# Kernel tuning notes

Hardware: AMD Instinct MI355X
Metric: run time of the kernel (lower is better)

## Reference

```python
"""Two layers of a chunk-causal hybrid streaming-encoder trunk.

Each layer (Conformer macaron order, adaLN conditioned on c):
  x += 1/2 * gate1 * SwiGLU(mod1(RMSNorm(x)))
  x += gate2 * HybridMixer(mod2(RMSNorm(x)))
  x += 1/2 * gate3 * SwiGLU(mod3(RMSNorm(x)))
  x  = RMSNorm(x)                      (Conformer block-final norm)
HybridMixer: one combined input projection feeding three parallel branches
  A differential attention (QK-norm, shared T5 relative bias, block-causal chunk mask)
  B HGRN2 gated linear recurrence with state expansion and layer-wise forget lower bound
  C GLA linear attention with low-rank data-dependent decay
each branch projected to D_MODEL, merged by per-channel sigmoid gates (Griffin style),
then one output projection.
Inputs: x (BATCH, SEQ, D_MODEL), c (BATCH, D_MODEL), parameters stacked over DEPTH.
Output: (BATCH, SEQ, D_MODEL).
"""
import math
import jax, jax.numpy as jnp
from jax import lax

D_MODEL = 2048
BATCH = 8
SEQ = 4096
DEPTH = 2

CHUNK = 64
Q_BLOCK = 128
MIX_WIDTH = D_MODEL // 2
N_BRANCH = 3
H_A = MIX_WIDTH // 128
DH_A = 64
H_B = MIX_WIDTH // 128
DK_B = MIX_WIDTH // H_B
DV_B = MIX_WIDTH // H_B
H_C = 4
DK_C = MIX_WIDTH // (2 * H_C)
DV_C = MIX_WIDTH // H_C
GLA_GATE_RANK = 16
GLA_GATE_NORM = 16.0
D_FF = 11 * D_MODEL // 4
N_BUCKETS = 32
MAX_DISTANCE = 128
EPS = 1e-6

IN_SIZES = (
    H_A * 2 * DH_A, H_A * 2 * DH_A, H_A * 2 * DH_A,
    H_B * DK_B, H_B * DK_B, H_B * DV_B, H_B * DV_B,
    H_C * DK_C, H_C * DK_C, H_C * DV_C, H_C * DV_C, GLA_GATE_RANK,
    N_BRANCH * D_MODEL,
)
D_IN = sum(IN_SIZES)


def rms_norm(x, gain):
    x32 = x.astype(jnp.float32)
    y = x32 * lax.rsqrt(jnp.mean(x32 * x32, axis=-1, keepdims=True) + EPS)
    return (y * gain.astype(jnp.float32)).astype(x.dtype)


def modulate(x, gain, shift, scale):
    return rms_norm(x, gain) * (1.0 + scale[:, None, :]) + shift[:, None, :]


def swiglu(h, w_gate, w_up, w_down):
    return (jax.nn.silu(h @ w_gate) * (h @ w_up)) @ w_down


def split_cols(u):
    out, idx = [], 0
    for size in IN_SIZES:
        out.append(u[..., idx:idx + size])
        idx += size
    return out


def t5_bucket(rel):
    half = N_BUCKETS // 2
    max_exact = half // 2
    ret = jnp.where(rel > 0, half, 0)
    n = jnp.abs(rel)
    nf = jnp.maximum(n, 1).astype(jnp.float32)
    large = max_exact + (jnp.log(nf / max_exact) / math.log(MAX_DISTANCE / max_exact)
                         * (half - max_exact)).astype(jnp.int32)
    large = jnp.minimum(large, half - 1)
    return ret + jnp.where(n < max_exact, n, large)


def diff_attention(q, k, v, rel_bias, lam, lam_init, out_gain):
    seq = q.shape[1]
    scale = DH_A ** -0.5
    outs = []
    for blk in range(seq // Q_BLOCK):
        q0, end = blk * Q_BLOCK, (blk + 1) * Q_BLOCK
        logits = jnp.einsum('bqhmd,bkhmd->bhmqk', q[:, q0:end], k[:, :end]).astype(jnp.float32) * scale
        qpos = jnp.arange(q0, end)
        kpos = jnp.arange(end)
        bias = rel_bias[t5_bucket(kpos[None, :] - qpos[:, None])].astype(jnp.float32)
        logits = logits + jnp.transpose(bias, (2, 0, 1))[None, :, None]
        visible = (kpos[None, :] // CHUNK) <= (qpos[:, None] // CHUNK)
        probs = jax.nn.softmax(jnp.where(visible, logits, -jnp.inf), axis=-1)
        weights = probs[:, :, 0] - lam * probs[:, :, 1]
        outs.append(jnp.einsum('bhqk,bkhe->bqhe', weights.astype(v.dtype), v[:, :end]))
    o = jnp.concatenate(outs, axis=1)
    return rms_norm(o, out_gain) * (1.0 - lam_init)


def chunk_gated_linear_attention(q, k, v, log_f):
    bsz, seq, heads, dk = q.shape
    dv = v.shape[-1]
    n = seq // CHUNK

    def to_chunks(t):
        return t.astype(jnp.float32).reshape(bsz, n, CHUNK, heads, t.shape[-1]).transpose(1, 0, 3, 2, 4)

    qc, kc, vc, gc = to_chunks(q), to_chunks(k), to_chunks(v), to_chunks(log_f)
    causal = jnp.tril(jnp.ones((CHUNK, CHUNK), dtype=bool))

    def step(state, inp):
        qi, ki, vi, gi = inp
        b = jnp.cumsum(gi, axis=-2)
        diff = b[..., :, None, :] - b[..., None, :, :]
        decay = jnp.exp(jnp.where(causal[:, :, None], diff, -jnp.inf))
        scores = jnp.einsum('bhtd,bhsd,bhtsd->bhts', qi, ki, decay)
        o = jnp.einsum('bhts,bhsv->bhtv', scores, vi) + jnp.einsum('bhtd,bhdv->bhtv', qi * jnp.exp(b), state)
        b_last = b[..., -1:, :]
        state = jnp.exp(b_last[..., 0, :])[..., :, None] * state + jnp.einsum(
            'bhsd,bhsv->bhdv', ki * jnp.exp(b_last - b), vi)
        return state, o

    state0 = jnp.zeros((bsz, heads, dk, dv), jnp.float32)
    _, o = lax.scan(step, state0, (qc, kc, vc, gc))
    return o.transpose(1, 0, 3, 2, 4).reshape(bsz, seq, heads, dv).astype(v.dtype)


def hybrid_mixer(h, lam_init, w_in, qk_gain, lam_vec, diff_gain, rel_bias, lb,
                 hgrn_gain, gla_w_up, gla_b, gla_gain, w_branch, w_out):
    bsz, seq = h.shape[0], h.shape[1]
    u = h @ w_in
    aq, ak, av, bq, bf, bi, bg, cq, ck, cv, cr, cgd, gate_logits = split_cols(u)

    aq = rms_norm(aq.reshape(bsz, seq, H_A, 2, DH_A), qk_gain[0])
    ak = rms_norm(ak.reshape(bsz, seq, H_A, 2, DH_A), qk_gain[1])
    lv = lam_vec.astype(jnp.float32)
    lam = jnp.exp(jnp.sum(lv[0] * lv[1])) - jnp.exp(jnp.sum(lv[2] * lv[3])) + lam_init
    ya = diff_attention(aq, ak, av.reshape(bsz, seq, H_A, 2 * DH_A), rel_bias, lam, lam_init,
                        diff_gain).reshape(bsz, seq, MIX_WIDTH)

    lb_h = lb.reshape(H_B, DK_B)
    zf = bf.reshape(bsz, seq, H_B, DK_B).astype(jnp.float32)
    log_f = jnp.logaddexp(jnp.log(lb_h), jnp.log1p(-lb_h) + jax.nn.log_sigmoid(zf))
    k_b = (1.0 - lb_h) * jax.nn.sigmoid(-zf)
    ob = chunk_gated_linear_attention(bq.reshape(bsz, seq, H_B, DK_B), k_b,
                                      bi.reshape(bsz, seq, H_B, DV_B), log_f)
    yb = rms_norm(ob * jax.nn.sigmoid(bg).reshape(bsz, seq, H_B, DV_B), hgrn_gain).reshape(bsz, seq, MIX_WIDTH)

    log_a = jax.nn.log_sigmoid((cgd @ gla_w_up + gla_b).astype(jnp.float32)) / GLA_GATE_NORM
    oc = chunk_gated_linear_attention(cq.reshape(bsz, seq, H_C, DK_C) * (DK_C ** -0.5),
                                      ck.reshape(bsz, seq, H_C, DK_C),
                                      cv.reshape(bsz, seq, H_C, DV_C),
                                      log_a.reshape(bsz, seq, H_C, DK_C))
    yc = (rms_norm(oc, gla_gain) * jax.nn.silu(cr.reshape(bsz, seq, H_C, DV_C))).reshape(bsz, seq, MIX_WIDTH)

    ys = jnp.stack([ya, yb, yc], axis=2)
    z = jnp.einsum('bsnc,ncd->bsnd', ys, w_branch)
    g = jax.nn.sigmoid(gate_logits.reshape(bsz, seq, N_BRANCH, D_MODEL))
    return jnp.sum(g * z, axis=2) @ w_out


def setup_inputs(seed: int = 0) -> dict:
    key = jax.random.key(seed)
    ks = jax.random.split(key, 20)

    def nrm(k, shape, scale):
        return jax.random.normal(k, shape, jnp.float32) * scale

    return {
        'x': nrm(ks[0], (BATCH, SEQ, D_MODEL), 1.0),
        'c': nrm(ks[1], (BATCH, D_MODEL), 1.0),
        'w_ada': nrm(ks[2], (DEPTH, D_MODEL, 9 * D_MODEL), 0.5 * D_MODEL ** -0.5),
        'b_ada': nrm(ks[3], (DEPTH, 9 * D_MODEL), 0.02),
        'norm_gains': 1.0 + nrm(ks[4], (DEPTH, 4, D_MODEL), 0.02),
        'ffn_w_gate': nrm(ks[5], (DEPTH, 2, D_MODEL, D_FF), D_MODEL ** -0.5),
        'ffn_w_up': nrm(ks[6], (DEPTH, 2, D_MODEL, D_FF), D_MODEL ** -0.5),
        'ffn_w_down': nrm(ks[7], (DEPTH, 2, D_FF, D_MODEL), D_FF ** -0.5),
        'w_in': nrm(ks[8], (DEPTH, D_MODEL, D_IN), D_MODEL ** -0.5),
        'qk_gains': 1.0 + nrm(ks[9], (DEPTH, 2, DH_A), 0.02),
        'diff_lambda': nrm(ks[10], (DEPTH, 4, DH_A), 0.1),
        'diff_out_gain': 1.0 + nrm(ks[11], (DEPTH, 2 * DH_A), 0.02),
        'rel_bias': nrm(ks[12], (N_BUCKETS, H_A), 0.5),
        'hgrn_lb_logits': nrm(ks[13], (DEPTH, H_B * DK_B), 1.0),
        'hgrn_out_gain': 1.0 + nrm(ks[14], (DEPTH, DV_B), 0.02),
        'gla_w_gate_up': nrm(ks[15], (DEPTH, GLA_GATE_RANK, H_C * DK_C), GLA_GATE_RANK ** -0.5),
        'gla_b_gate': nrm(ks[16], (DEPTH, H_C * DK_C), 0.1),
        'gla_out_gain': 1.0 + nrm(ks[17], (DEPTH, DV_C), 0.02),
        'w_branch': nrm(ks[18], (DEPTH, N_BRANCH, MIX_WIDTH, D_MODEL), MIX_WIDTH ** -0.5),
        'w_out': nrm(ks[19], (DEPTH, D_MODEL, D_MODEL), D_MODEL ** -0.5),
    }


def reference(x, c, w_ada, b_ada, norm_gains, ffn_w_gate, ffn_w_up, ffn_w_down, w_in,
              qk_gains, diff_lambda, diff_out_gain, rel_bias, hgrn_lb_logits, hgrn_out_gain,
              gla_w_gate_up, gla_b_gate, gla_out_gain, w_branch, w_out):
    lb_all = jnp.cumsum(jax.nn.softmax(hgrn_lb_logits.astype(jnp.float32), axis=0), axis=0)
    lb_all = lb_all - lb_all[0]
    cond = jax.nn.silu(c)
    bsz = c.shape[0]
    for l in range(DEPTH):
        mod = (cond @ w_ada[l] + b_ada[l]).reshape(bsz, 3, 3, D_MODEL)
        shift, scale, gate = mod[:, :, 0], mod[:, :, 1], mod[:, :, 2]
        lam_init = 0.8 - 0.6 * math.exp(-0.3 * l)

        h = modulate(x, norm_gains[l, 0], shift[:, 0], scale[:, 0])
        x = x + 0.5 * gate[:, 0, None, :] * swiglu(h, ffn_w_gate[l, 0], ffn_w_up[l, 0], ffn_w_down[l, 0])

        h = modulate(x, norm_gains[l, 1], shift[:, 1], scale[:, 1])
        x = x + gate[:, 1, None, :] * hybrid_mixer(
            h, lam_init, w_in[l], qk_gains[l], diff_lambda[l], diff_out_gain[l], rel_bias,
            lb_all[l], hgrn_out_gain[l], gla_w_gate_up[l], gla_b_gate[l], gla_out_gain[l],
            w_branch[l], w_out[l])

        h = modulate(x, norm_gains[l, 2], shift[:, 2], scale[:, 2])
        x = x + 0.5 * gate[:, 2, None, :] * swiglu(h, ffn_w_gate[l, 1], ffn_w_up[l, 1], ffn_w_down[l, 1])

        x = rms_norm(x, norm_gains[l, 3])
    return x
```

## Files before the change

kernel.hip:

```cpp
#include <hip/hip_runtime.h>
#include <cstdio>
#include <cstdint>

#define GAS __attribute__((address_space(1)))
#define LAS __attribute__((address_space(3)))
typedef unsigned short bf16;
typedef short bf16x8 __attribute__((ext_vector_type(8)));
typedef float f32x4 __attribute__((ext_vector_type(4)));
typedef float f32x16 __attribute__((ext_vector_type(16)));
typedef unsigned u32x4 __attribute__((ext_vector_type(4)));
typedef unsigned u32x2 __attribute__((ext_vector_type(2)));
typedef short s16x4 __attribute__((ext_vector_type(4)));
typedef short v4i16_t __attribute__((ext_vector_type(4)));
typedef _Float16 h16x8 __attribute__((ext_vector_type(8)));

constexpr int D = 2048, NBATCH = 8, SEQ = 4096, M = NBATCH * SEQ, FF = 5632, NIN = 16400, NWIN = 16384, MIXW = 1024;
constexpr int MH = M / 2;
constexpr int NMOD = 9 * D;
constexpr float EPS = 1e-6f;
constexpr float LOG2E = 1.4426950408889634f;

constexpr size_t MiB = 1u << 20;
constexpr size_t WS_CTL = 0, CTL_ZERO_BYTES = 1 * MiB;
constexpr size_t WS_MOD = 1 * MiB;
constexpr size_t SZ_WGU = (size_t)2 * FF * D * 2, SZ_WD = (size_t)D * FF * 2, SZ_WIN = (size_t)NWIN * D * 2, SZ_WB = (size_t)3 * D * MIXW * 2, SZ_WO = (size_t)D * D * 2;
constexpr size_t WS_WGU = 4 * MiB;
constexpr size_t WS_WD = WS_WGU + 4 * SZ_WGU;
constexpr size_t WS_WIN = WS_WD + 4 * SZ_WD;
constexpr size_t WS_WB = WS_WIN + 2 * SZ_WIN;
constexpr size_t WS_WO = WS_WB + 2 * SZ_WB;
constexpr size_t WS_H = WS_WO + 2 * SZ_WO;
constexpr size_t WS_AR = WS_H + (size_t)M * D * 2;
constexpr size_t SZ_UA = (size_t)MH * 3072 * 2, SZ_UB = (size_t)MH * 4096 * 2, SZ_UC = (size_t)MH * 3584 * 2, SZ_UG = (size_t)MH * 6144 * 2, SZ_Y = (size_t)MH * 3072 * 2;
constexpr size_t WS_UA = WS_AR, WS_UB = WS_UA + SZ_UA, WS_UC = WS_UB + SZ_UB, WS_UG = WS_UC + SZ_UC, WS_Y = WS_UG + SZ_UG,
    WS_DB = WS_Y + SZ_Y, WS_DC = WS_DB + (size_t)(MH / 16) * 1024 * 4, WS_XH = WS_DC + (size_t)(MH / 16) * 512 * 4, WS_WLR = WS_XH + (size_t)M * D * 2, WS_LR = WS_WLR + (size_t)2 * 16 * D * 2, WS_END = WS_LR + (size_t)2 * M * 16 * 4;
constexpr size_t WS_ACT = WS_AR;
static_assert(WS_ACT + (size_t)M * FF * 2 <= WS_END, "act fits in the arena");
static_assert(WS_END <= (size_t)1400 * MiB, "workspace budget");
constexpr int CW_BAR = 4096;
constexpr int CW_QUEUE = 16384;

constexpr int RING_BYTES = 139264;
constexpr int LDSCTL_OFF = RING_BYTES, MISC_OFF = LDSCTL_OFF + 320;
constexpr int LDS_BYTES = 147456;

__device__ __forceinline__ unsigned cvt_pk_bf16(float lo, float hi) { unsigned r; asm volatile("v_cvt_pk_bf16_f32 %0, %1, %2" : "=v"(r) : "v"(lo), "v"(hi)); return r; }
__device__ __forceinline__ float bflo(unsigned w) { return __uint_as_float(w << 16); }
__device__ __forceinline__ float bfhi(unsigned w) { return __uint_as_float(w & 0xffff0000u); }
__device__ __forceinline__ void h8_to_f(const h16x8 v, f32x4& a, f32x4& b) { a = (f32x4){(float)v[0], (float)v[1], (float)v[2], (float)v[3]}; b = (f32x4){(float)v[4], (float)v[5], (float)v[6], (float)v[7]}; }
__device__ __forceinline__ h16x8 f_to_h8(const f32x4 a, const f32x4 b) { return (h16x8){(_Float16)a[0], (_Float16)a[1], (_Float16)a[2], (_Float16)a[3], (_Float16)b[0], (_Float16)b[1], (_Float16)b[2], (_Float16)b[3]}; }
__device__ __forceinline__ float wave_sum(float v) {
#pragma unroll
    for (int o = 1; o < 64; o <<= 1) v += __shfl_xor(v, o);
    return v;
}
__device__ __forceinline__ float wave_max(float v) {
#pragma unroll
    for (int o = 1; o < 64; o <<= 1) v = fmaxf(v, __shfl_xor(v, o));
    return v;
}
__device__ __forceinline__ float fast_rcp(float x) { return __builtin_amdgcn_rcpf(x); }
__device__ __forceinline__ float fast_exp2(float x) { return __builtin_amdgcn_exp2f(x); }
__device__ __forceinline__ float sigmoidf_(float x) { return fast_rcp(1.0f + fast_exp2(-x * LOG2E)); }
__device__ __forceinline__ float siluf_(float x) { return x * sigmoidf_(x); }

namespace pg8 {
constexpr int BM = 256, BK = 64, HALF = 128, HTB = HALF * BK * 2, STAGE_BYTES = 8 * HTB, NXCD = 8, WGM = 8;
__host__ __device__ __forceinline__ int lds_byte(int r, int c) { const int st = (r >> 4) * 2 + (c >> 5), rr = r & 15, cc = c & 31, ob = rr * 64 + cc * 2; return st * 1024 + (ob ^ (((ob >> 9) & 1) << 5)); }
// ... 177 lines not shown
    static constexpr bool PERM = true, CHAIN = false;
    bf16 *UA, *UB, *UC, *UG; const float* qkg;
    __device__ __forceinline__ void operator()(f32x4 (&acc)[2][2][4][2], const Unit& u, int wr, int wc, int fr, int fq) const {
        const int row0 = u.pm * BM + wr * 64 + fr;
        if (u.pn < 8) {
            const float* gp = qkg + (u.pn < 4 ? 0 : 64) + 8 * fq; const float qs = u.pn < 4 ? 0.125f * LOG2E : 1.0f;
            f32x4 gv[2][2];
#pragma unroll
            for (int bj = 0; bj < 2; ++bj)
#pragma unroll
                for (int n = 0; n < 2; ++n) gv[bj][n] = *(const f32x4*)(gp + 32 * bj + 4 * n) * qs;
#pragma unroll
            for (int ai = 0; ai < 2; ++ai)
#pragma unroll
                for (int m = 0; m < 4; ++m) {
                    float ss = 0.f;
#pragma unroll
                    for (int bj = 0; bj < 2; ++bj)
#pragma unroll
                        for (int n = 0; n < 2; ++n) { const f32x4 v = acc[ai][bj][m][n]; ss += (v[0] * v[0] + v[1] * v[1]) + (v[2] * v[2] + v[3] * v[3]); }
                    ss += __shfl_xor(ss, 16); ss += __shfl_xor(ss, 32);
                    const float rstd = 1.0f / sqrtf(ss * (1.0f / 64.0f) + EPS);
                    bf16* rowp = UA + (size_t)(row0 + ai * HALF + m * 16) * 3072 + u.pn * 256 + 64 * wc + 8 * fq;
#pragma unroll
                    for (int bj = 0; bj < 2; ++bj) { const f32x4 v0 = acc[ai][bj][m][0] * rstd * gv[bj][0], v1 = acc[ai][bj][m][1] * rstd * gv[bj][1];
                        u32x4 w; w.x = cvt_pk_bf16(v0[0], v0[1]); w.y = cvt_pk_bf16(v0[2], v0[3]); w.z = cvt_pk_bf16(v1[0], v1[1]); w.w = cvt_pk_bf16(v1[2], v1[3]);
                        *(u32x4*)(rowp + 32 * bj) = w; }
                }
            return;
        }
        bf16* dst; int ld, c0; bool sg = false;
        if (u.pn < 12) { dst = UA; ld = 3072; c0 = u.pn * 256; }
        else if (u.pn < 28) { dst = UB; ld = 4096; c0 = (u.pn - 12) * 256; }
        else if (u.pn < 40) { dst = UC; ld = 3584; c0 = (u.pn - 28) * 256; }
        else { dst = UG; ld = 6144; c0 = (u.pn - 40) * 256; sg = true; }
        const int col0 = c0 + wc * 32 + 8 * fq;
#pragma unroll
        for (int ai = 0; ai < 2; ++ai)
#pragma unroll
            for (int m = 0; m < 4; ++m) { bf16* rowp = dst + (size_t)(row0 + ai * HALF + m * 16) * ld + col0;
#pragma unroll
                for (int bj = 0; bj < 2; ++bj) { f32x4 v0 = acc[ai][bj][m][0], v1 = acc[ai][bj][m][1];
                    if (sg) {
                        u32x2 w8; w8.x = 0u; w8.y = 0u;
#pragma unroll
                        for (int e = 0; e < 4; ++e) { w8.x = __builtin_amdgcn_cvt_pk_u8_f32(sigmoidf_(v0[e]) * 254.0f + 1.0f, e, w8.x); w8.y = __builtin_amdgcn_cvt_pk_u8_f32(sigmoidf_(v1[e]) * 254.0f + 1.0f, e, w8.y); }
                        *(u32x2*)((unsigned char*)UG + (size_t)(row0 + ai * HALF + m * 16) * 6144 + col0 + bj * HALF) = w8;
                    } else {
                    u32x4 w; w.x = cvt_pk_bf16(v0[0], v0[1]); w.y = cvt_pk_bf16(v0[2], v0[3]); w.z = cvt_pk_bf16(v1[0], v1[1]); w.w = cvt_pk_bf16(v1[2], v1[3]);
                    *(u32x4*)(rowp + bj * HALF) = w; } } }
    }
};
struct EpiMerge {
    static constexpr bool PERM = true, CHAIN = true;
    const bf16* UG; bf16* Mb;
    __device__ __forceinline__ void operator()(f32x4 (&acc)[2][2][4][2], const Unit& u, int wr, int wc, int fr, int fq) const {
        const int row0 = u.pm * BM + wr * 64 + fr, col0 = u.pn * BM + wc * 32 + 8 * fq;
        const unsigned char* gb = (const unsigned char*)UG + (size_t)row0 * 6144 + (size_t)u.n * D + col0;
        const bool mid = u.n < 2; const int doff = mid ? D : 0;
#pragma unroll
        for (int ai = 0; ai < 2; ++ai) {
            u32x2 gw[4][2], g2[4][2];
#pragma unroll
            for (int m = 0; m < 4; ++m)
#pragma unroll
                for (int bj = 0; bj < 2; ++bj) { const unsigned char* p = gb + (size_t)(ai * HALF + m * 16) * 6144 + bj * HALF; gw[m][bj] = *(const u32x2*)p; g2[m][bj] = *(const u32x2*)(p + doff); }
#pragma unroll
            for (int m = 0; m < 4; ++m)
// ... 125 lines not shown
            for (int b = 0; b < 8; ++b) mod[((size_t)l * 8 + b) * NMOD + col] = acc[b] + bb;
        }
    }
    LAS float* scr = (LAS float*)(lds + 65536 + wave * 8704);
    static_assert(65536 + 8 * 8704 <= RING_BYTES, "prologue LDS");
    const int gw = (int)blockIdx.x * 8 + wave, NGW = (int)gridDim.x * 8;
    constexpr int I_G = (D / 64) * (FF / 32);
    constexpr int I_IN = (D / 64) * 512;
    constexpr int I_B = (MIXW / 64) * (D / 32);
    constexpr int I_O = (D / 64) * (D / 32);
    constexpr int I_F = 256;
    constexpr int PER_L = 6 * I_G + I_IN + 3 * I_B + I_O + I_F;
    for (int it = gw; it < 2 * PER_L; it += NGW) {
        const int l = it / PER_L; int r = it % PER_L;
        if (r < 6 * I_G) {
            const int which = r / I_G, q = r % I_G, j = which & 1, kind = which >> 1;
            if (kind < 2) {
                const int nblk = FF / 32, kb = q / nblk, nb = q % nblk, n0 = nb * 32, k0 = kb * 64;
                const float* W = (kind == 0 ? in.w_gate : in.w_up) + ((size_t)(l * 2 + j) * D + k0) * FF + n0;
                bf16* WT = (bf16*)(ws + WS_WGU + (size_t)(l * 2 + j) * SZ_WGU) + (size_t)(256 * (n0 >> 7) + 128 * kind + (n0 & 127)) * D + k0;
                transpose_item(W, FF, WT, D, scr, lane);
            } else {
                const int nblk = D / 32, kb = q / nblk, nb = q % nblk, n0 = nb * 32, k0 = kb * 64;
                const float* W = in.w_down + ((size_t)(l * 2 + j) * FF + k0) * D + n0;
                bf16* WT = (bf16*)(ws + WS_WD + (size_t)(l * 2 + j) * SZ_WD) + (size_t)n0 * FF + k0;
                transpose_item(W, D, WT, FF, scr, lane);
            }
            continue;
        }
        r -= 6 * I_G;
        if (r < I_IN) {
            const int kb = r / 512, nb = r % 512, k0 = kb * 64;
            const int srcc = nb < 320 ? nb * 32 : 10256 + (nb - 320) * 32;
            int dstr = nb < 320 ? nb * 32 : 10240 + (nb - 320) * 32;
            if (nb < 64) { const int r0 = (nb * 32) & 255; dstr = (nb * 32 & ~255) + 128 * ((r0 & 63) >> 5) + 32 * (r0 >> 6); }
            const float* W = in.w_in + ((size_t)l * D + k0) * NIN + srcc;
            bf16* WT = (bf16*)(ws + WS_WIN + (size_t)l * SZ_WIN) + (size_t)dstr * D + k0;
            transpose_item(W, NIN, WT, D, scr, lane);
            continue;
        }
        r -= I_IN;
        if (r < 3 * I_B) {
            const int n = r / I_B, q = r % I_B, nblk = D / 32, kb = q / nblk, nb = q % nblk, n0 = nb * 32, k0 = kb * 64;
            const float* W = in.w_branch + ((size_t)(l * 3 + n) * MIXW + k0) * D + n0;
            bf16* WT = (bf16*)(ws + WS_WB + (size_t)l * SZ_WB) + ((size_t)n * D + n0) * MIXW + k0;
            transpose_item(W, D, WT, MIXW, scr, lane);
            continue;
        }
        r -= 3 * I_B;
        if (r < I_O) {
            const int nblk = D / 32, kb = r / nblk, nb = r % nblk, n0 = nb * 32, k0 = kb * 64;
            const float* W = in.w_out + ((size_t)l * D + k0) * D + n0;
            bf16* WT = (bf16*)(ws + WS_WO + (size_t)l * SZ_WO) + (size_t)n0 * D + k0;
            transpose_item(W, D, WT, D, scr, lane);
            continue;
        }
        r -= I_O;
        {
            const int kb = r >> 3, jcb = r & 7, k = kb * 64 + lane;
            if (jcb == 0) {
                const float* wr_ = in.w_in + ((size_t)l * D + k) * NIN + 10240;
                bf16* WT = (bf16*)(ws + WS_WLR) + (size_t)l * 16 * D + k;
#pragma unroll
                for (int q = 0; q < 4; ++q) { const f32x4 t = *(const f32x4*)(wr_ + 4 * q);
#pragma unroll
                    for (int e = 0; e < 4; ++e) WT[(size_t)(4 * q + e) * D] = (bf16)(cvt_pk_bf16(t[e], 0.f) & 0xffffu); }
            }
        }
    }
}

template <int MODE, bool SRC32, bool LR = false>
__device__ __forceinline__ void phase_mod(const float* x32, _Float16* xh, float* out32, bf16* h, const float* gprev, const float* gain, const float* shiftv, const float* scalev, int wave, int lane, const bf16* wlr = nullptr, float* lrout = nullptr) {
    const int blk = (int)blockIdx.x, b = blk >> 5, r0 = blk * 128 + wave * 16;
    f32x4 A[8], Sh[8], G3[8];
#pragma unroll
    for (int k = 0; k < 8; ++k) {
        const int d = 512 * (k >> 1) + 8 * lane + 4 * (k & 1);
        if (MODE != 2) { const f32x4 g = *(const f32x4*)(gain + d), sc = *(const f32x4*)(scalev + (size_t)b * NMOD + d); A[k] = g * (sc + 1.0f); Sh[k] = *(const f32x4*)(shiftv + (size_t)b * NMOD + d); }
        if (MODE != 0) G3[k] = *(const f32x4*)(gprev + d);
    }
    for (int i = 0; i < 16; ++i) {
        const size_t ro = (size_t)(r0 + i) * D + 8 * lane;
        f32x4 v[8]; float ss = 0.f;
#pragma unroll
        for (int j = 0; j < 4; ++j) {
            if (SRC32) { v[2 * j] = *(const f32x4*)(x32 + ro + 512 * j); v[2 * j + 1] = *(const f32x4*)(x32 + ro + 512 * j + 4); }
            else h8_to_f(*(const h16x8*)(xh + ro + 512 * j), v[2 * j], v[2 * j + 1]);
        }
#pragma unroll
        for (int k = 0; k < 8; ++k) ss += (v[k][0] * v[k][0] + v[k][1] * v[k][1]) + (v[k][2] * v[k][2] + v[k][3] * v[k][3]);
        ss = wave_sum(ss);
        float rstd = 1.0f / sqrtf(ss * (1.0f / D) + EPS);
        if (MODE != 0) {
            float s2 = 0.f;
#pragma unroll
            for (int k = 0; k < 8; ++k) { v[k] = v[k] * rstd * G3[k]; s2 += (v[k][0] * v[k][0] + v[k][1] * v[k][1]) + (v[k][2] * v[k][2] + v[k][3] * v[k][3]); }
#pragma unroll
            for (int j = 0; j < 4; ++j) {
                if (MODE == 1) *(h16x8*)(xh + ro + 512 * j) = f_to_h8(v[2 * j], v[2 * j + 1]);
                else { *(f32x4*)(out32 + ro + 512 * j) = v[2 * j]; *(f32x4*)(out32 + ro + 512 * j + 4) = v[2 * j + 1]; }
            }
            if (MODE == 2) continue;
            s2 = wave_sum(s2);
            rstd = 1.0f / sqrtf(s2 * (1.0f / D) + EPS);
        }
#pragma unroll
        for (int j = 0; j < 4; ++j) { const f32x4 o0 = v[2 * j] * rstd * A[2 * j] + Sh[2 * j], o1 = v[2 * j + 1] * rstd * A[2 * j + 1] + Sh[2 * j + 1];
            u32x4 w; w.x = cvt_pk_bf16(o0[0], o0[1]); w.y = cvt_pk_bf16(o0[2], o0[3]); w.z = cvt_pk_bf16(o1[0], o1[1]); w.w = cvt_pk_bf16(o1[2], o1[3]);
            *(u32x4*)(h + ro + 512 * j) = w; }
    }
    if (LR) {
        asm volatile("s_waitcnt vmcnt(0)" ::: "memory");
        const bf16* ap = h + (size_t)(r0 + (lane & 15)) * D + 8 * (lane >> 4);
        const bf16* bp = wlr + (size_t)(lane & 15) * D + 8 * (lane >> 4);
        f32x4 acc0 = (f32x4){0.f, 0.f, 0.f, 0.f}, acc1 = (f32x4){0.f, 0.f, 0.f, 0.f};
#pragma unroll 1
        for (int k0 = 0; k0 < D; k0 += 256) {
            bf16x8 fa[8], fb[8];
#pragma unroll
            for (int q = 0; q < 8; ++q) { fa[q] = *(const bf16x8*)(ap + k0 + 32 * q); fb[q] = *(const bf16x8*)(bp + k0 + 32 * q); }
#pragma unroll
            for (int q = 0; q < 8; q += 2) { acc0 = __builtin_amdgcn_mfma_f32_16x16x32_bf16(fa[q], fb[q], acc0, 0, 0, 0); acc1 = __builtin_amdgcn_mfma_f32_16x16x32_bf16(fa[q + 1], fb[q + 1], acc1, 0, 0, 0); }
        }
        acc0 = acc0 + acc1;
#pragma unroll
        for (int i = 0; i < 4; ++i) lrout[(size_t)(r0 + 4 * (lane >> 4) + i) * 16 + (lane & 15)] = acc0[i];
    }
}

__device__ __forceinline__ void st_wt32(void* p, unsigned v) { __hip_atomic_store((unsigned*)p, v, __ATOMIC_RELAXED, __HIP_MEMORY_SCOPE_AGENT); }
__device__ __forceinline__ void st_wt128(void* p, u32x4 v) { __hip_atomic_store((unsigned long long*)p, (unsigned long long)v.x | ((unsigned long long)v.y << 32), __ATOMIC_RELAXED, __HIP_MEMORY_SCOPE_AGENT);
    __hip_atomic_store((unsigned long long*)p + 1, (unsigned long long)v.z | ((unsigned long long)v.w << 32), __ATOMIC_RELAXED, __HIP_MEMORY_SCOPE_AGENT); }
__device__ __forceinline__ void item_publish(unsigned* cnt, int tid) {
    asm volatile("s_waitcnt vmcnt(0)" ::: "memory"); __syncthreads();
    if (tid == 0) __hip_atomic_fetch_add(cnt, 1u, __ATOMIC_RELAXED, __HIP_MEMORY_SCOPE_AGENT);
}
__device__ __forceinline__ void item_wait(unsigned* cnt, unsigned want, int tid) {
    if (tid == 0) { unsigned spins = 0;
        while (__hip_atomic_load(cnt, __ATOMIC_RELAXED, __HIP_MEMORY_SCOPE_AGENT) < want) { __builtin_amdgcn_s_sleep(4); if (++spins > (1u << 22)) break; }
        __builtin_amdgcn_fence(__ATOMIC_ACQUIRE, "agent"); asm volatile("s_waitcnt vmcnt(0)" ::: "memory"); }
    __syncthreads();
}

__device__ __forceinline__ void unpack16(const u32x4 a, const u32x4 b, float (&v)[16]) {
    v[0] = bflo(a.x); v[1] = bfhi(a.x); v[2] = bflo(a.y); v[3] = bfhi(a.y); v[4] = bflo(a.z); v[5] = bfhi(a.z); v[6] = bflo(a.w); v[7] = bfhi(a.w);
    v[8] = bflo(b.x); v[9] = bfhi(b.x); v[10] = bflo(b.y); v[11] = bfhi(b.y); v[12] = bflo(b.z); v[13] = bfhi(b.z); v[14] = bflo(b.w); v[15] = bfhi(b.w);
}
__device__ __forceinline__ void pack16(const float (&v)[16], u32x4& a, u32x4& b) {
    a.x = cvt_pk_bf16(v[0], v[1]); a.y = cvt_pk_bf16(v[2], v[3]); a.z = cvt_pk_bf16(v[4], v[5]); a.w = cvt_pk_bf16(v[6], v[7]);
    b.x = cvt_pk_bf16(v[8], v[9]); b.y = cvt_pk_bf16(v[10], v[11]); b.z = cvt_pk_bf16(v[12], v[13]); b.w = cvt_pk_bf16(v[14], v[15]);
}
struct ScanBufs { float *DB, *DC; };
__device__ __forceinline__ void phase_pre(bf16* UB, bf16* UC, const ScanBufs sb, int layer, const float* lb_logits, const float* gla_b, const float* lr, const float* gup, int it0, int it_end, int it_step, int lane) {
    for (int it = it0; it < it_end; it += it_step) {
        const int ck = it / 12, sub = it - ck * 12; const size_t row0 = (size_t)ck * 16;
        {
            const int type = sub < 8 ? 0 : 1, hh = type == 0 ? sub : sub - 8, ch = hh * 128 + 2 * lane, nch = type == 0 ? 1024 : 512;
            bf16* U = type == 0 ? UB : UC; const int ld = type == 0 ? 4096 : 3584;
            bf16* qp = U + row0 * ld + ch; bf16* fp = U + row0 * ld + (type == 0 ? 1024 : 3072) + ch; bf16* kp = U + row0 * ld + (type == 0 ? 1024 : 512) + ch;
            float par[2];
#pragma unroll
            for (int e = 0; e < 2; ++e) par[e] = type == 0 ? (layer == 0 ? 0.f : 1.0f / (1.0f + __expf(lb_logits[ch + e] - lb_logits[1024 + ch + e]))) : gla_b[ch + e];
            unsigned qw[16], fw[16], kw[16];
#pragma unroll
            for (int i = 0; i < 16; ++i) { qw[i] = *(const unsigned*)(qp + (size_t)i * ld); fw[i] = type == 0 ? *(const unsigned*)(fp + (size_t)i * ld) : 0u; kw[i] = type != 0 ? *(const unsigned*)(kp + (size_t)i * ld) : 0u; }
            float qo[2][16], po[2][16]; float Dv[2];
#pragma unroll
            for (int e = 0; e < 2; ++e) {
                float P = 1.0f;
                float upw[16];
#pragma unroll
                for (int j = 0; j < 16; ++j) upw[j] = type != 0 ? gup[j * 512 + ch + e] : 0.f;
#pragma unroll
                for (int i = 0; i < 16; ++i) {
                    const float qv = e ? bfhi(qw[i]) : bflo(qw[i]); float zv = e ? bfhi(fw[i]) : bflo(fw[i]);
                    if (type != 0) { zv = 0.f;
#pragma unroll
                        for (int q = 0; q < 4; ++q) { const f32x4 t = *(const f32x4*)(lr + (row0 + i) * 16 + 4 * q); zv += (t[0] * upw[4 * q] + t[1] * upw[4 * q + 1]) + (t[2] * upw[4 * q + 2] + t[3] * upw[4 * q + 3]); } }
                    float ff, kf;
                    if (type == 0) {
                        const float en = fast_exp2(-fabsf(zv) * LOG2E);
                        const float sp = fast_rcp(1.0f + en), sn = en * sp;
                        const float s1 = zv >= 0.f ? sp : sn, s0 = zv >= 0.f ? sn : sp;
                        kf = (1.0f - par[e]) * s0; ff = par[e] + (1.0f - par[e]) * s1; qo[e][i] = qv;
                    } else {
                        const float xg = zv + par[e];
                        const float lsg = fminf(xg, 0.f) - __logf(1.0f + fast_exp2(-fabsf(xg) * LOG2E));
                        ff = fast_exp2(lsg * (LOG2E / 16.0f)); kf = e ? bfhi(kw[i]) : bflo(kw[i]); qo[e][i] = qv * 0.08838834764831845f;
                    }
                    P *= ff;
                    qo[e][i] *= P; po[e][i] = kf * fminf(fast_rcp(P), 5.5e34f);
                }
                Dv[e] = P;
            }
#pragma unroll
            for (int i = 0; i < 16; ++i) { st_wt32(qp + (size_t)i * ld, cvt_pk_bf16(qo[0][i], qo[1][i])); st_wt32(kp + (size_t)i * ld, cvt_pk_bf16(po[0][i], po[1][i])); }
            float* dp = (type == 0 ? sb.DB : sb.DC) + (size_t)ck * nch + ch;
            st_wt32(dp, __float_as_uint(Dv[0])); st_wt32(dp + 1, __float_as_uint(Dv[1]));
        }
    }
}

__device__ __forceinline__ void phase_post(const bf16* UB, const bf16* UC, bf16* Y, const float* hg  , const float* gg  , int r_0, int r_end, int r_step, int lane) {
    float g1[16], g2[16];
#pragma unroll
    for (int e = 0; e < 16; ++e) { g1[e] = hg[16 * (lane & 7) + e]; g2[e] = gg[16 * (lane & 15) + e]; }
    for (int r = r_0; r < r_end; r += r_step) {
        {
            const bf16* po = UB + (size_t)r * 4096 + 2048 + 16 * lane; const bf16* pg = UB + (size_t)r * 4096 + 3072 + 16 * lane;
            float v[16], g[16]; unpack16(*(const u32x4*)po, *(const u32x4*)(po + 8), v); unpack16(*(const u32x4*)pg, *(const u32x4*)(pg + 8), g);
            float ss = 0.f;
// ... 262 lines not shown
    in.qk_gains = a.in[9]; in.diff_lambda = a.in[10]; in.diff_out_gain = a.in[11]; in.rel_bias = a.in[12]; in.lb_logits = a.in[13]; in.hgrn_gain = a.in[14]; in.gla_w_up = a.in[15];
    in.gla_b = a.in[16]; in.gla_gain = a.in[17]; in.w_branch = a.in[18]; in.w_out = a.in[19];
    float* out = a.out;
    float* mod = (float*)(ws + WS_MOD);
    bf16* H = (bf16*)(ws + WS_H); bf16* ACT = (bf16*)(ws + WS_ACT);
    bf16* UA = (bf16*)(ws + WS_UA); bf16* UB = (bf16*)(ws + WS_UB); bf16* UC = (bf16*)(ws + WS_UC); bf16* UG = (bf16*)(ws + WS_UG); bf16* Y = (bf16*)(ws + WS_Y); _Float16* XH = (_Float16*)(ws + WS_XH);
    const ScanBufs sb{(float*)(ws + WS_DB), (float*)(ws + WS_DC)};
    int ph = 0;
#define IN_(k) (lo <= (k) && (k) < hi)
#define SEAM() do { if (IN_(ph) && IN_(ph + 1)) xcd_barrier(bar); ++ph; asm volatile("" : "+v"(tid_)); lane_ = tid_ & 63; wave_ = __builtin_amdgcn_readfirstlane(tid_ >> 6); } while (0)
    int tid_ = tid, lane_ = lane, wave_ = wave;
#define PBAR() do { if (hi - lo > 1) xcd_barrier(bar); asm volatile("" : "+v"(tid_)); lane_ = tid_ & 63; wave_ = __builtin_amdgcn_readfirstlane(tid_ >> 6); } while (0)

    for (int rep = 0; rep < (PROBE == 7 ? 2 : 1); ++rep) { if (rep) PBAR();
    if (IN_(ph)) phase_prologue(in, ws, lds, tid_, wave_, lane_); }
    SEAM();
    for (int l = 0; l < 2; ++l) {
        const float* modl = mod + (size_t)l * 8 * NMOD;
        const float* gains = in.norm_gains + (size_t)l * 4 * D;
        const float lam_init = l == 0 ? 0.2f : 0.35550906759f;
        if (IN_(ph)) {
            if (l == 0) phase_mod<0, true>(in.x, nullptr, nullptr, H, nullptr, gains, modl, modl + D, wave_, lane_);
            else phase_mod<1, false>(nullptr, XH, nullptr, H, in.norm_gains + (size_t)(l - 1) * 4 * D + 3 * D, gains, modl, modl + D, wave_, lane_);
        }
        SEAM();
        for (int rep = 0; rep < (PROBE == 1 ? 2 : 1); ++rep) { if (rep) PBAR();
        if (IN_(ph)) { pg8::Gemm g{H, (const bf16*)(ws + WS_WGU + (size_t)(l * 2 + 0) * SZ_WGU), D, D, D, 0, 0}; pg8::StaticOrder S; S.init(M, 2 * FF, G, blk, 1);
            pg8::EpiSwiglu E{ACT}; pg8::gemm_phase(lds, g, S, E, tid_); } }
        SEAM();
        if (IN_(ph)) { pg8::Gemm g{ACT, (const bf16*)(ws + WS_WD + (size_t)(l * 2 + 0) * SZ_WD), FF, FF, FF, 0, 0}; pg8::StaticOrder S; S.init(M, D, G, blk, 1);
            pg8::EpiResid E{l == 0 ? in.x : nullptr, XH, modl + 2 * D, 0.5f, 0}; pg8::gemm_phase(lds, g, S, E, tid_); }
        SEAM();
        for (int rep = 0; rep < (PROBE == 4 ? 2 : 1); ++rep)
        if (IN_(ph)) phase_mod<0, false, true>(nullptr, XH, nullptr, H, nullptr, gains + D, modl + 3 * D, modl + 4 * D, wave_, lane_, (const bf16*)(ws + WS_WLR) + (size_t)l * 16 * D, (float*)(ws + WS_LR) + (size_t)l * M * 16);
        SEAM();
        for (int half = 0; half < 2; ++half) {
            bf16* Hh = H + (size_t)half * MH * D;
            if (IN_(ph)) { pg8::Gemm g{Hh, (const bf16*)(ws + WS_WIN + (size_t)l * SZ_WIN), D, D, D, 0, 0}; pg8::StaticOrder S; S.init(MH, NWIN, G, blk, 1);
                pg8::EpiWin E{UA, UB, UC, UG, in.qk_gains + l * 128}; pg8::gemm_phase(lds, g, S, E, tid_);
                if (PROBE == 2) { PBAR(); pg8::gemm_phase(lds, g, S, E, tid_); } }
            SEAM();
            if (IN_(ph)) {
                constexpr int Q_PRE = 768, Q_SCAN = Q_PRE + 64, Q_ATT = Q_SCAN + 1024, Q_POST = Q_ATT + 256;
                unsigned* qh = ctl + CW_QUEUE + 64 * (l * 2 + half);
                unsigned* pre_cnt = ctl + CW_QUEUE + 64 * (8 + l * 2 + half); unsigned* scan_cnt = ctl + CW_QUEUE + 64 * (16 + l * 2 + half);
                for (;;) {
                    if (tid_ == 0) MISC[16] = __hip_atomic_fetch_add(qh, 1u, __ATOMIC_RELAXED, __HIP_MEMORY_SCOPE_AGENT);
                    __syncthreads();
                    const int item = (int)MISC[16];
                    __syncthreads();
                    if (item >= Q_POST) break;
                    int t2 = tid_; asm volatile("" : "+v"(t2)); const int l2 = t2 & 63, w2 = __builtin_amdgcn_readfirstlane(t2 >> 6);
                    if (item < Q_PRE) { phase_pre(UB, UC, sb, l, in.lb_logits, in.gla_b + l * 512, (const float*)(ws + WS_LR) + ((size_t)l * M + (size_t)half * MH) * 16, in.gla_w_up + (size_t)l * 16 * 512, item * 16 + w2, item * 16 + 16, 8, l2); item_publish(pre_cnt, t2); }
                    else if (item < Q_PRE + 32) { const int id = item - Q_PRE; scan_unit(lds, UB, UC, sb, pre_cnt, Q_PRE, scan_cnt, 0, id >> 3, id & 7, 0, t2, w2, l2); }
                    else if (item < Q_SCAN) { const int id = item - Q_PRE - 32; scan_unit(lds, UB, UC, sb, pre_cnt, Q_PRE, scan_cnt, 1, id >> 3, (id >> 1) & 3, id & 1, t2, w2, l2); }
                    else if (item < Q_ATT) { const int id = item - Q_SCAN, qb = 31 - ((id & 255) >> 3), bh = (id >> 8) * 8 + (id & 7);
                        attn_unit(lds, UA, Y, bh >> 3, bh & 7, qb, in.qk_gains + l * 128, in.rel_bias, in.diff_lambda + l * 256, in.diff_out_gain + l * 128, lam_init, t2, w2, l2); }
                    else { const int id = item - Q_ATT; item_wait(scan_cnt, 64u, t2); phase_post(UB, UC, Y, in.hgrn_gain + l * 128, in.gla_gain + l * 256, id * 64 + w2, id * 64 + 64, 8, l2); }
                }
            }
            SEAM();
            if (IN_(ph)) { pg8::Gemm g{Y, (const bf16*)(ws + WS_WB + (size_t)l * SZ_WB), 3072, MIXW, MIXW, (size_t)MIXW, (size_t)D * MIXW}; pg8::StaticOrder S; S.init(MH, D, G, blk, 3);
                pg8::EpiMerge E{UG, Hh}; pg8::gemm_phase(lds, g, S, E, tid_);
                if (PROBE == 6) { PBAR(); pg8::gemm_phase(lds, g, S, E, tid_); } }
            SEAM();
        }
        if (IN_(ph)) { pg8::Gemm g{H, (const bf16*)(ws + WS_WO + (size_t)l * SZ_WO), D, D, D, 0, 0}; pg8::StaticOrder S; S.init(M, D, G, blk, 1);
            pg8::EpiResid E{nullptr, XH, modl + 5 * D, 1.0f, 0}; pg8::gemm_phase(lds, g, S, E, tid_); }
        SEAM();
        for (int rep = 0; rep < (PROBE == 4 ? 2 : 1); ++rep)
        if (IN_(ph)) phase_mod<0, false>(nullptr, XH, nullptr, H, nullptr, gains + 2 * D, modl + 6 * D, modl + 7 * D, wave_, lane_);
        SEAM();
        for (int rep = 0; rep < (PROBE == 1 ? 2 : 1); ++rep) { if (rep) PBAR();
        if (IN_(ph)) { pg8::Gemm g{H, (const bf16*)(ws + WS_WGU + (size_t)(l * 2 + 1) * SZ_WGU), D, D, D, 0, 0}; pg8::StaticOrder S; S.init(M, 2 * FF, G, blk, 1);
            pg8::EpiSwiglu E{ACT}; pg8::gemm_phase(lds, g, S, E, tid_); } }
        SEAM();
        if (IN_(ph)) { pg8::Gemm g{ACT, (const bf16*)(ws + WS_WD + (size_t)(l * 2 + 1) * SZ_WD), FF, FF, FF, 0, 0}; pg8::StaticOrder S; S.init(M, D, G, blk, 1);
            pg8::EpiResid E{nullptr, XH, modl + 8 * D, 0.5f, 0}; pg8::gemm_phase(lds, g, S, E, tid_); }
        SEAM();
    }
    if (IN_(ph)) phase_mod<2, false>(nullptr, XH, out, nullptr, in.norm_gains + (size_t)1 * 4 * D + 3 * D, nullptr, nullptr, nullptr, wave_, lane_);
#undef IN_
#undef SEAM
#undef PBAR
}

// ... 21 lines not shown
```

Measured before the change: 14.77 ms.

## Fold GLA low-rank gate up-projection into input-projection weights

The rank-16 gate down-projection and the up-projection are precomposed at weight-prep time into a 512-column block appended to the combined input weight. The main GEMM then writes full-width gate logits into UC directly. This drops the separate low-rank MFMA pass in the modulation phase, the LR scratch buffer, and the per-element 16-term dot products in phase_pre. In exchange the input GEMM gains 512 output columns. The work queue also hands out the first three rounds of pre items statically by block index and only uses the atomic counter after that, which reduces contention on the counter.

```diff
diff --git a/kernel.hip b/kernel.hip
--- a/kernel.hip
+++ b/kernel.hip
@@ -14,7 +14,7 @@
 typedef short v4i16_t __attribute__((ext_vector_type(4)));
 typedef _Float16 h16x8 __attribute__((ext_vector_type(8)));
 
-constexpr int D = 2048, NBATCH = 8, SEQ = 4096, M = NBATCH * SEQ, FF = 5632, NIN = 16400, NWIN = 16384, MIXW = 1024;
+constexpr int D = 2048, NBATCH = 8, SEQ = 4096, M = NBATCH * SEQ, FF = 5632, NIN = 16400, NWIN = 16896, MIXW = 1024;
 constexpr int MH = M / 2;
 constexpr int NMOD = 9 * D;
 constexpr float EPS = 1e-6f;
@@ -33,7 +33,7 @@
 constexpr size_t WS_AR = WS_H + (size_t)M * D * 2;
 constexpr size_t SZ_UA = (size_t)MH * 3072 * 2, SZ_UB = (size_t)MH * 4096 * 2, SZ_UC = (size_t)MH * 3584 * 2, SZ_UG = (size_t)MH * 6144 * 2, SZ_Y = (size_t)MH * 3072 * 2;
 constexpr size_t WS_UA = WS_AR, WS_UB = WS_UA + SZ_UA, WS_UC = WS_UB + SZ_UB, WS_UG = WS_UC + SZ_UC, WS_Y = WS_UG + SZ_UG,
-    WS_DB = WS_Y + SZ_Y, WS_DC = WS_DB + (size_t)(MH / 16) * 1024 * 4, WS_XH = WS_DC + (size_t)(MH / 16) * 512 * 4, WS_WLR = WS_XH + (size_t)M * D * 2, WS_LR = WS_WLR + (size_t)2 * 16 * D * 2, WS_END = WS_LR + (size_t)2 * M * 16 * 4;
+    WS_DB = WS_Y + SZ_Y, WS_DC = WS_DB + (size_t)(MH / 16) * 1024 * 4, WS_XH = WS_DC + (size_t)(MH / 16) * 512 * 4, WS_END = WS_XH + (size_t)M * D * 2;
 constexpr size_t WS_ACT = WS_AR;
 static_assert(WS_ACT + (size_t)M * FF * 2 <= WS_END, "act fits in the arena");
 static_assert(WS_END <= (size_t)1400 * MiB, "workspace budget");
@@ -277,8 +277,8 @@
         bf16* dst; int ld, c0; bool sg = false;
         if (u.pn < 12) { dst = UA; ld = 3072; c0 = u.pn * 256; }
         else if (u.pn < 28) { dst = UB; ld = 4096; c0 = (u.pn - 12) * 256; }
-        else if (u.pn < 40) { dst = UC; ld = 3584; c0 = (u.pn - 28) * 256; }
-        else { dst = UG; ld = 6144; c0 = (u.pn - 40) * 256; sg = true; }
+        else if (u.pn < 42) { dst = UC; ld = 3584; c0 = (u.pn - 28) * 256; }
+        else { dst = UG; ld = 6144; c0 = (u.pn - 42) * 256; sg = true; }
         const int col0 = c0 + wc * 32 + 8 * fq;
 #pragma unroll
         for (int ai = 0; ai < 2; ++ai)
@@ -470,7 +470,7 @@
         if (r < I_IN) {
             const int kb = r / 512, nb = r % 512, k0 = kb * 64;
             const int srcc = nb < 320 ? nb * 32 : 10256 + (nb - 320) * 32;
-            int dstr = nb < 320 ? nb * 32 : 10240 + (nb - 320) * 32;
+            int dstr = nb < 320 ? nb * 32 : 10752 + (nb - 320) * 32;
             if (nb < 64) { const int r0 = (nb * 32) & 255; dstr = (nb * 32 & ~255) + 128 * ((r0 & 63) >> 5) + 32 * (r0 >> 6); }
             const float* W = in.w_in + ((size_t)l * D + k0) * NIN + srcc;
             bf16* WT = (bf16*)(ws + WS_WIN + (size_t)l * SZ_WIN) + (size_t)dstr * D + k0;
@@ -496,20 +496,24 @@
         r -= I_O;
         {
             const int kb = r >> 3, jcb = r & 7, k = kb * 64 + lane;
-            if (jcb == 0) {
-                const float* wr_ = in.w_in + ((size_t)l * D + k) * NIN + 10240;
-                bf16* WT = (bf16*)(ws + WS_WLR) + (size_t)l * 16 * D + k;
-#pragma unroll
-                for (int q = 0; q < 4; ++q) { const f32x4 t = *(const f32x4*)(wr_ + 4 * q);
-#pragma unroll
-                    for (int e = 0; e < 4; ++e) WT[(size_t)(4 * q + e) * D] = (bf16)(cvt_pk_bf16(t[e], 0.f) & 0xffffu); }
-            }
-        }
-    }
-}
-
-template <int MODE, bool SRC32, bool LR = false>
-__device__ __forceinline__ void phase_mod(const float* x32, _Float16* xh, float* out32, bf16* h, const float* gprev, const float* gain, const float* shiftv, const float* scalev, int wave, int lane, const bf16* wlr = nullptr, float* lrout = nullptr) {
+            const float* wr_ = in.w_in + ((size_t)l * D + k) * NIN + 10240;
+            float wv[16];
+#pragma unroll
+            for (int q = 0; q < 4; ++q) { const f32x4 t = *(const f32x4*)(wr_ + 4 * q); wv[4 * q] = t[0]; wv[4 * q + 1] = t[1]; wv[4 * q + 2] = t[2]; wv[4 * q + 3] = t[3]; }
+            const float* up = in.gla_w_up + (size_t)l * 16 * 512 + jcb * 64;
+            bf16* WT = (bf16*)(ws + WS_WIN + (size_t)l * SZ_WIN) + (size_t)(10240 + jcb * 64) * D + k;
+            for (int jc = 0; jc < 64; ++jc) {
+                float a = 0.f;
+#pragma unroll
+                for (int q = 0; q < 16; ++q) a += wv[q] * up[q * 512 + jc];
+                WT[(size_t)jc * D] = (bf16)(cvt_pk_bf16(a, 0.f) & 0xffffu);
+            }
+        }
+    }
+}
+
+template <int MODE, bool SRC32>
+__device__ __forceinline__ void phase_mod(const float* x32, _Float16* xh, float* out32, bf16* h, const float* gprev, const float* gain, const float* shiftv, const float* scalev, int wave, int lane) {
     const int blk = (int)blockIdx.x, b = blk >> 5, r0 = blk * 128 + wave * 16;
     f32x4 A[8], Sh[8], G3[8];
 #pragma unroll
@@ -547,23 +551,6 @@
         for (int j = 0; j < 4; ++j) { const f32x4 o0 = v[2 * j] * rstd * A[2 * j] + Sh[2 * j], o1 = v[2 * j + 1] * rstd * A[2 * j + 1] + Sh[2 * j + 1];
             u32x4 w; w.x = cvt_pk_bf16(o0[0], o0[1]); w.y = cvt_pk_bf16(o0[2], o0[3]); w.z = cvt_pk_bf16(o1[0], o1[1]); w.w = cvt_pk_bf16(o1[2], o1[3]);
             *(u32x4*)(h + ro + 512 * j) = w; }
-    }
-    if (LR) {
-        asm volatile("s_waitcnt vmcnt(0)" ::: "memory");
-        const bf16* ap = h + (size_t)(r0 + (lane & 15)) * D + 8 * (lane >> 4);
-        const bf16* bp = wlr + (size_t)(lane & 15) * D + 8 * (lane >> 4);
-        f32x4 acc0 = (f32x4){0.f, 0.f, 0.f, 0.f}, acc1 = (f32x4){0.f, 0.f, 0.f, 0.f};
-#pragma unroll 1
-        for (int k0 = 0; k0 < D; k0 += 256) {
-            bf16x8 fa[8], fb[8];
-#pragma unroll
-            for (int q = 0; q < 8; ++q) { fa[q] = *(const bf16x8*)(ap + k0 + 32 * q); fb[q] = *(const bf16x8*)(bp + k0 + 32 * q); }
-#pragma unroll
-            for (int q = 0; q < 8; q += 2) { acc0 = __builtin_amdgcn_mfma_f32_16x16x32_bf16(fa[q], fb[q], acc0, 0, 0, 0); acc1 = __builtin_amdgcn_mfma_f32_16x16x32_bf16(fa[q + 1], fb[q + 1], acc1, 0, 0, 0); }
-        }
-        acc0 = acc0 + acc1;
-#pragma unroll
-        for (int i = 0; i < 4; ++i) lrout[(size_t)(r0 + 4 * (lane >> 4) + i) * 16 + (lane & 15)] = acc0[i];
     }
 }
 
@@ -590,7 +577,7 @@
     b.x = cvt_pk_bf16(v[8], v[9]); b.y = cvt_pk_bf16(v[10], v[11]); b.z = cvt_pk_bf16(v[12], v[13]); b.w = cvt_pk_bf16(v[14], v[15]);
 }
 struct ScanBufs { float *DB, *DC; };
-__device__ __forceinline__ void phase_pre(bf16* UB, bf16* UC, const ScanBufs sb, int layer, const float* lb_logits, const float* gla_b, const float* lr, const float* gup, int it0, int it_end, int it_step, int lane) {
+__device__ __forceinline__ void phase_pre(bf16* UB, bf16* UC, const ScanBufs sb, int layer, const float* lb_logits, const float* gla_b, int it0, int it_end, int it_step, int lane) {
     for (int it = it0; it < it_end; it += it_step) {
         const int ck = it / 12, sub = it - ck * 12; const size_t row0 = (size_t)ck * 16;
         {
@@ -602,20 +589,14 @@
             for (int e = 0; e < 2; ++e) par[e] = type == 0 ? (layer == 0 ? 0.f : 1.0f / (1.0f + __expf(lb_logits[ch + e] - lb_logits[1024 + ch + e]))) : gla_b[ch + e];
             unsigned qw[16], fw[16], kw[16];
 #pragma unroll
-            for (int i = 0; i < 16; ++i) { qw[i] = *(const unsigned*)(qp + (size_t)i * ld); fw[i] = type == 0 ? *(const unsigned*)(fp + (size_t)i * ld) : 0u; kw[i] = type != 0 ? *(const unsigned*)(kp + (size_t)i * ld) : 0u; }
+            for (int i = 0; i < 16; ++i) { qw[i] = *(const unsigned*)(qp + (size_t)i * ld); fw[i] = *(const unsigned*)(fp + (size_t)i * ld); kw[i] = type != 0 ? *(const unsigned*)(kp + (size_t)i * ld) : 0u; }
             float qo[2][16], po[2][16]; float Dv[2];
 #pragma unroll
             for (int e = 0; e < 2; ++e) {
                 float P = 1.0f;
-                float upw[16];
-#pragma unroll
-                for (int j = 0; j < 16; ++j) upw[j] = type != 0 ? gup[j * 512 + ch + e] : 0.f;
 #pragma unroll
                 for (int i = 0; i < 16; ++i) {
-                    const float qv = e ? bfhi(qw[i]) : bflo(qw[i]); float zv = e ? bfhi(fw[i]) : bflo(fw[i]);
-                    if (type != 0) { zv = 0.f;
-#pragma unroll
-                        for (int q = 0; q < 4; ++q) { const f32x4 t = *(const f32x4*)(lr + (row0 + i) * 16 + 4 * q); zv += (t[0] * upw[4 * q] + t[1] * upw[4 * q + 1]) + (t[2] * upw[4 * q + 2] + t[3] * upw[4 * q + 3]); } }
+                    const float qv = e ? bfhi(qw[i]) : bflo(qw[i]), zv = e ? bfhi(fw[i]) : bflo(fw[i]);
                     float ff, kf;
                     if (type == 0) {
                         const float en = fast_exp2(-fabsf(zv) * LOG2E);
@@ -944,7 +925,7 @@
             pg8::EpiResid E{l == 0 ? in.x : nullptr, XH, modl + 2 * D, 0.5f, 0}; pg8::gemm_phase(lds, g, S, E, tid_); }
         SEAM();
         for (int rep = 0; rep < (PROBE == 4 ? 2 : 1); ++rep)
-        if (IN_(ph)) phase_mod<0, false, true>(nullptr, XH, nullptr, H, nullptr, gains + D, modl + 3 * D, modl + 4 * D, wave_, lane_, (const bf16*)(ws + WS_WLR) + (size_t)l * 16 * D, (float*)(ws + WS_LR) + (size_t)l * M * 16);
+        if (IN_(ph)) phase_mod<0, false>(nullptr, XH, nullptr, H, nullptr, gains + D, modl + 3 * D, modl + 4 * D, wave_, lane_);
         SEAM();
         for (int half = 0; half < 2; ++half) {
             bf16* Hh = H + (size_t)half * MH * D;
@@ -956,14 +937,15 @@
                 constexpr int Q_PRE = 768, Q_SCAN = Q_PRE + 64, Q_ATT = Q_SCAN + 1024, Q_POST = Q_ATT + 256;
                 unsigned* qh = ctl + CW_QUEUE + 64 * (l * 2 + half);
                 unsigned* pre_cnt = ctl + CW_QUEUE + 64 * (8 + l * 2 + half); unsigned* scan_cnt = ctl + CW_QUEUE + 64 * (16 + l * 2 + half);
-                for (;;) {
-                    if (tid_ == 0) MISC[16] = __hip_atomic_fetch_add(qh, 1u, __ATOMIC_RELAXED, __HIP_MEMORY_SCOPE_AGENT);
+                for (int seq = 0;; ++seq) {
+                    if (seq >= 3) { if (tid_ == 0) MISC[16] = Q_PRE + __hip_atomic_fetch_add(qh, 1u, __ATOMIC_RELAXED, __HIP_MEMORY_SCOPE_AGENT); }
+                    else if (tid_ == 0) MISC[16] = (unsigned)(blk + 256 * seq);
                     __syncthreads();
                     const int item = (int)MISC[16];
                     __syncthreads();
                     if (item >= Q_POST) break;
                     int t2 = tid_; asm volatile("" : "+v"(t2)); const int l2 = t2 & 63, w2 = __builtin_amdgcn_readfirstlane(t2 >> 6);
-                    if (item < Q_PRE) { phase_pre(UB, UC, sb, l, in.lb_logits, in.gla_b + l * 512, (const float*)(ws + WS_LR) + ((size_t)l * M + (size_t)half * MH) * 16, in.gla_w_up + (size_t)l * 16 * 512, item * 16 + w2, item * 16 + 16, 8, l2); item_publish(pre_cnt, t2); }
+                    if (item < Q_PRE) { phase_pre(UB, UC, sb, l, in.lb_logits, in.gla_b + l * 512, item * 16 + w2, item * 16 + 16, 8, l2); item_publish(pre_cnt, t2); }
                     else if (item < Q_PRE + 32) { const int id = item - Q_PRE; scan_unit(lds, UB, UC, sb, pre_cnt, Q_PRE, scan_cnt, 0, id >> 3, id & 7, 0, t2, w2, l2); }
                     else if (item < Q_SCAN) { const int id = item - Q_PRE - 32; scan_unit(lds, UB, UC, sb, pre_cnt, Q_PRE, scan_cnt, 1, id >> 3, (id >> 1) & 3, id & 1, t2, w2, l2); }
                     else if (item < Q_ATT) { const int id = item - Q_SCAN, qb = 31 - ((id & 255) >> 3), bh = (id >> 8) * 8 + (id & 7);
```

Measured after the change: 14.74 ms. About the same (-0.2%).
